# Performance work log

Hardware: AMD Instinct MI355X
Metric: run time of the kernel (lower is better)

## Reference

```python
"""Hybrid bidirectional encoder trunk (2 layers) with parallel head groups, applied to two request groups with shared weights.

Each layer: adaLN-modulated RMSNorm -> one combined input projection whose columns are split among
  A) multi-scale centred pooling mixer (4 channel groups, windows 2/4/8/16),
  B) LongNet-style dilated sliding-window attention (8 heads, patterns (128,1),(512,4),(2048,16), partial rotary),
  C) chunked gMLP spatial gating (4 head groups, 128x128 position-mixing matrices),
-> concatenation -> one output projection -> gated residual; then adaLN-modulated RMSNorm -> squared-ReLU MLP -> gated residual.
Final RMSNorm.

Inputs:  x_prompt (BATCH, SEQ, D_MODEL), x_sample (DEC_BATCH, DEC_SEQ, D_MODEL),
         c_prompt (BATCH, D_MODEL), c_sample (DEC_BATCH, D_MODEL), weights stacked over DEPTH.
Outputs: (y_prompt (BATCH, SEQ, D_MODEL), y_sample (DEC_BATCH, DEC_SEQ, D_MODEL)).
"""
import jax, jax.numpy as jnp
from jax import lax

D_MODEL = 1024
BATCH = 2
SEQ = 16384
DEPTH = 2
DEC_BATCH = 8
DEC_SEQ = 8192

HEAD_DIM = 64
POOL_WINDOWS = (2, 4, 8, 16)
POOL_GROUPS = len(POOL_WINDOWS)
POOL_WIDTH = D_MODEL // 4
POOL_GROUP_DIM = POOL_WIDTH // POOL_GROUPS
ATTN_WIDTH = D_MODEL // 2
ATTN_HEADS = ATTN_WIDTH // HEAD_DIM
DILATED_PATTERNS = ((128, 1), (512, 4), (2048, 16))
ROT_DIM = HEAD_DIM // 4
ROPE_THETA = 500000.0
SGU_WIDTH = D_MODEL // 4
SGU_GROUPS = 4
SGU_GROUP_DIM = SGU_WIDTH // SGU_GROUPS
SGU_CHUNK = 128
MIX_WIDTH = POOL_WIDTH + ATTN_WIDTH + SGU_WIDTH
PROJ_WIDTH = POOL_WIDTH + 3 * ATTN_WIDTH + 2 * SGU_WIDTH
D_FF = 4 * D_MODEL
N_MOD = 6
EPS = 1e-6
MASK_VALUE = -1e30


def rms_norm(x, g):
    xf = x.astype(jnp.float32)
    y = xf * lax.rsqrt(jnp.mean(xf * xf, axis=-1, keepdims=True) + EPS)
    return (y * g.astype(jnp.float32)).astype(x.dtype)


def pool_mixer(h, pool_w, pool_scale):
    """h (B,S,POOL_WIDTH): centred window mean minus token, per-group linear map, per-channel scale."""
    B, S, _ = h.shape
    hf = h.astype(jnp.float32).reshape(B, S, POOL_GROUPS, POOL_GROUP_DIM)
    cs = jnp.concatenate([jnp.zeros((B, 1, POOL_GROUPS, POOL_GROUP_DIM), jnp.float32),
                          jnp.cumsum(hf, axis=1)], axis=1)
    pos = jnp.arange(S)
    outs = []
    for g, win in enumerate(POOL_WINDOWS):
        lo = jnp.clip(pos - win // 2, 0, S)
        hi = jnp.clip(pos + win // 2, 0, S)
        win_sum = cs[:, hi, g] - cs[:, lo, g]
        cnt = (hi - lo).astype(jnp.float32)[None, :, None]
        outs.append(win_sum / cnt - hf[:, :, g])
    p = jnp.stack(outs, axis=2).astype(h.dtype)
    y = jnp.einsum('bsgc,gcd->bsgd', p, pool_w).reshape(B, S, POOL_WIDTH)
    return y * pool_scale


def partial_rotary(x, pos):
    """x (B,S,H,dh); rotate the first ROT_DIM dims of each head."""
    inv_freq = ROPE_THETA ** (-jnp.arange(0, ROT_DIM, 2, dtype=jnp.float32) / ROT_DIM)
    ang = pos.astype(jnp.float32)[:, None] * inv_freq[None, :]
    cos = jnp.cos(ang)[None, :, None, :]
    sin = jnp.sin(ang)[None, :, None, :]
    xf = x.astype(jnp.float32)
    x1 = xf[..., :ROT_DIM // 2]
    x2 = xf[..., ROT_DIM // 2:ROT_DIM]
    out = jnp.concatenate([x1 * cos - x2 * sin, x2 * cos + x1 * sin, xf[..., ROT_DIM:]], axis=-1)
    return out.astype(x.dtype)


def band_attention(q, k, v, half):
    """Banded attention |i-j| <= half over (N,L,H,dh) using query blocks of size `half`
    and keys from the previous, current and next block. Returns normalised output,
    row max and softmax denominator (all float32)."""
    N, L, H, dh = q.shape
    blk = half
    nb = -(-L // blk)
    Lp = nb * blk
    qb = jnp.pad(q, ((0, 0), (0, Lp - L), (0, 0), (0, 0))).reshape(N, nb, blk, H, dh)

    def neighbourhood(t):
        tb = jnp.pad(t, ((0, 0), (blk, Lp - L + blk), (0, 0), (0, 0))).reshape(N, nb + 2, blk, H, dh)
        return jnp.concatenate([tb[:, :-2], tb[:, 1:-1], tb[:, 2:]], axis=2)

    kb = neighbourhood(k)
    vb = neighbourhood(v)
    qpos = jnp.arange(Lp).reshape(nb, blk)
    kpos = jnp.arange(nb)[:, None] * blk - blk + jnp.arange(3 * blk)[None, :]
    valid = ((jnp.abs(qpos[:, :, None] - kpos[:, None, :]) <= half)
             & (kpos[:, None, :] >= 0) & (kpos[:, None, :] < L))
    s = jnp.einsum('nbqhd,nbkhd->nbhqk', qb, kb).astype(jnp.float32) * (dh ** -0.5)
    s = jnp.where(valid[None, :, None], s, MASK_VALUE)
    m = jnp.max(s, axis=-1)
    p = jnp.exp(s - m[..., None])
    l = jnp.sum(p, axis=-1)
    o = jnp.einsum('nbhqk,nbkhd->nbqhd', p, vb.astype(jnp.float32))
    o = o / jnp.transpose(l, (0, 1, 3, 2))[..., None]
    o = o.reshape(N, Lp, H, dh)[:, :L]
    m = jnp.transpose(m, (0, 1, 3, 2)).reshape(N, Lp, H)[:, :L]
    l = jnp.transpose(l, (0, 1, 3, 2)).reshape(N, Lp, H)[:, :L]
    return o, m, l


def dilated_attention(q, k, v):
    """LongNet mixture of dilations, bidirectional: for each (window, d) each query attends to
    offsets k*d, |k*d| <= window/2 (itself included); keys gathered by stride via residue folding.
    Pattern outputs combined weighted by their softmax denominators. q,k,v (B,S,H,dh)."""
    B, S, H, dh = q.shape
    outs, ms, ls = [], [], []
    for win, d in DILATED_PATTERNS:
        half = win // (2 * d)
        Ld = S // d

        def fold(t):
            return t.reshape(B, Ld, d, H, dh).transpose(0, 2, 1, 3, 4).reshape(B * d, Ld, H, dh)

        o, m, l = band_attention(fold(q), fold(k), fold(v), half)
        outs.append(o.reshape(B, d, Ld, H, dh).transpose(0, 2, 1, 3, 4).reshape(B, S, H, dh))
        ms.append(m.reshape(B, d, Ld, H).transpose(0, 2, 1, 3).reshape(B, S, H))
        ls.append(l.reshape(B, d, Ld, H).transpose(0, 2, 1, 3).reshape(B, S, H))
    m_all = jnp.stack(ms)
    wts = jnp.stack(ls) * jnp.exp(m_all - jnp.max(m_all, axis=0, keepdims=True))
    o = jnp.sum(wts[..., None] * jnp.stack(outs), axis=0) / jnp.sum(wts, axis=0)[..., None]
    return o


def spatial_gating(z, sgu_w, sgu_b):
    """z (B,S,2*SGU_WIDTH): u * (W_s norm(v) + b) within chunks of SGU_CHUNK positions, per head group."""
    B, S, _ = z.shape
    u, v = z[..., :SGU_WIDTH], z[..., SGU_WIDTH:]
    vf = v.astype(jnp.float32).reshape(B, S // SGU_CHUNK, SGU_CHUNK, SGU_GROUPS, SGU_GROUP_DIM)
    mu = jnp.mean(vf, axis=-1, keepdims=True)
    var = jnp.mean(jnp.square(vf - mu), axis=-1, keepdims=True)
    vn = ((vf - mu) * lax.rsqrt(var + EPS)).astype(z.dtype)
    vm = jnp.einsum('gpq,bnqgc->bnpgc', sgu_w, vn) + jnp.transpose(sgu_b)[None, None, :, :, None]
    return u * vm.reshape(B, S, SGU_WIDTH)


def mixer(h, w_in, pool_w, pool_scale, sgu_w, sgu_b, w_out):
    B, S, _ = h.shape
    z = h @ w_in
    o1 = POOL_WIDTH
    o2 = o1 + ATTN_WIDTH
    o3 = o2 + ATTN_WIDTH
    o4 = o3 + ATTN_WIDTH
    za, zq, zk, zv, zc = z[..., :o1], z[..., o1:o2], z[..., o2:o3], z[..., o3:o4], z[..., o4:]
    ya = pool_mixer(za, pool_w, pool_scale)
    pos = jnp.arange(S)
    q = partial_rotary(zq.reshape(B, S, ATTN_HEADS, HEAD_DIM), pos)
    k = partial_rotary(zk.reshape(B, S, ATTN_HEADS, HEAD_DIM), pos)
    v = zv.reshape(B, S, ATTN_HEADS, HEAD_DIM)
    yb = dilated_attention(q, k, v).astype(h.dtype).reshape(B, S, ATTN_WIDTH)
    yc = spatial_gating(jax.nn.gelu(zc), sgu_w, sgu_b)
    return jnp.concatenate([ya, yb, yc], axis=-1) @ w_out


def trunk(x, c, w_ada, b_ada, g_mix, g_mlp, w_in, pool_w, pool_scale, sgu_w, sgu_b,
          w_out, w_up, w_down, g_final):
    c_act = jax.nn.silu(c)
    for l in range(DEPTH):
        mod = (c_act @ w_ada[l] + b_ada[l])[:, None, :]
        sh1, sc1, gt1, sh2, sc2, gt2 = jnp.split(mod, N_MOD, axis=-1)
        h = rms_norm(x, g_mix[l]) * (1 + sc1) + sh1
        x = x + gt1 * mixer(h, w_in[l], pool_w[l], pool_scale[l], sgu_w[l], sgu_b[l], w_out[l])
        h = rms_norm(x, g_mlp[l]) * (1 + sc2) + sh2
        x = x + gt2 * (jnp.square(jax.nn.relu(h @ w_up[l])) @ w_down[l])
    return rms_norm(x, g_final)


def setup_inputs(seed: int = 0) -> dict:
    key = jax.random.key(seed)
    ks = jax.random.split(key, 20)
    f32 = jnp.float32
    nrm = lambda k, shape, s: jax.random.normal(k, shape, f32) * s
    return {
        "x_prompt": nrm(ks[0], (BATCH, SEQ, D_MODEL), 1.0),
        "x_sample": nrm(ks[1], (DEC_BATCH, DEC_SEQ, D_MODEL), 1.0),
        "c_prompt": nrm(ks[2], (BATCH, D_MODEL), 1.0),
        "c_sample": nrm(ks[3], (DEC_BATCH, D_MODEL), 1.0),
        "w_ada": nrm(ks[4], (DEPTH, D_MODEL, N_MOD * D_MODEL), 0.5 * D_MODEL ** -0.5),
        "b_ada": nrm(ks[5], (DEPTH, N_MOD * D_MODEL), 0.02),
        "g_mix": 1.0 + nrm(ks[6], (DEPTH, D_MODEL), 0.02),
        "g_mlp": 1.0 + nrm(ks[7], (DEPTH, D_MODEL), 0.02),
        "w_in": nrm(ks[8], (DEPTH, D_MODEL, PROJ_WIDTH), D_MODEL ** -0.5),
        "pool_w": nrm(ks[9], (DEPTH, POOL_GROUPS, POOL_GROUP_DIM, POOL_GROUP_DIM), POOL_GROUP_DIM ** -0.5),
        "pool_scale": 1.0 + nrm(ks[10], (DEPTH, POOL_WIDTH), 0.02),
        "sgu_w": nrm(ks[11], (DEPTH, SGU_GROUPS, SGU_CHUNK, SGU_CHUNK), SGU_CHUNK ** -0.5),
        "sgu_b": 1.0 + nrm(ks[12], (DEPTH, SGU_GROUPS, SGU_CHUNK), 0.02),
        "w_out": nrm(ks[13], (DEPTH, MIX_WIDTH, D_MODEL), MIX_WIDTH ** -0.5),
        "w_up": nrm(ks[14], (DEPTH, D_MODEL, D_FF), D_MODEL ** -0.5),
        "w_down": nrm(ks[15], (DEPTH, D_FF, D_MODEL), D_FF ** -0.5),
        "g_final": 1.0 + nrm(ks[16], (D_MODEL,), 0.02),
    }


def reference(x_prompt, x_sample, c_prompt, c_sample, w_ada, b_ada, g_mix, g_mlp, w_in, pool_w,
              pool_scale, sgu_w, sgu_b, w_out, w_up, w_down, g_final):
    y_prompt = trunk(x_prompt, c_prompt, w_ada, b_ada, g_mix, g_mlp, w_in, pool_w, pool_scale,
                     sgu_w, sgu_b, w_out, w_up, w_down, g_final)
    y_sample = trunk(x_sample, c_sample, w_ada, b_ada, g_mix, g_mlp, w_in, pool_w, pool_scale,
                     sgu_w, sgu_b, w_out, w_up, w_down, g_final)
    return (y_prompt, y_sample)
```

## Files before the change

kernel.hip:

```cpp
#include <hip/hip_runtime.h>
#include <hip/hip_cooperative_groups.h>
#include <cstdio>
#include <cstdint>
namespace cg = cooperative_groups;
__device__ __forceinline__ int opaque_tid() { int t = threadIdx.x; asm volatile("" : "+v"(t)); return t; }
namespace pg8 {
#define PG8_LAS __attribute__((address_space(3)))
typedef unsigned short bf16_t;
typedef short bf16x8 __attribute__((ext_vector_type(8)));
typedef float f32x4 __attribute__((ext_vector_type(4)));
typedef unsigned u32x4 __attribute__((ext_vector_type(4)));
constexpr int BM = 256, BK = 64, HALF = 128, HTB = HALF * BK * 2  , STAGE_BYTES = 8 * HTB, NXCD = 8, WGM = 8;

__host__ __device__ __forceinline__ int lds_byte(int r, int c) { const int st = (r >> 4) * 2 + (c >> 5), rr = r & 15, cc = c & 31, ob = rr * 64 + cc * 2; return st * 1024 + (ob ^ (((ob >> 9) & 1) << 5)); }
__host__ __device__ __forceinline__ void stage_rc(int b, int& R, int& C) { const int st = b / 1024, sb = b % 1024, swz = sb ^ (((sb >> 9) & 1) << 5); R = (st >> 1) * 16 + swz / 64; C = (st & 1) * 32 + (swz % 64) / 2; }
__host__ __device__ __forceinline__ int perm32(int rho) { const int n = rho >> 4, i = rho & 15; return 8 * (i >> 2) + 4 * n + (i & 3); }

struct Unit { int pm, pn; };
struct Gemm { const bf16_t* A; const bf16_t* Bt; int M, N, K; };

struct StaticOrder {
    int nM, nN, nwg, G, c, rev;
    __host__ __device__ void init(int M, int N, int G_, int c_, int rev_ = 0) { nM = M / BM; nN = N / BM; nwg = nM * nN; G = G_; c = c_; rev = rev_; }
    __host__ __device__ bool next(int i, Unit& u) const {
// ... 211 lines not shown
        for (int t = 0; t < nt; t += 2) {
            const bool last = (t == nt - 2);
            const char* a1 = cA + (size_t)(t + 1) * kstep;
            const char* a2 = last ? nA : cA + (size_t)(t + 2) * kstep; const char* b2 = last ? nB : cB + (size_t)(t + 2) * kstep;
            const char* a3 = a2 + kstep; const char* b3 = b2 + kstep;
            if (last && has_next) S.a_ready(nxt);
            if constexpr (SP2) {
            PG8_LDB(B0, 0, 0); PG8_LDB(B1, 0, 1); PG8_SCHED; PG8_LDA(At, 0, 0); PG8_STAGE(PG8_SA(1, 1), a1 + hstep, voffA);
            PG8_WAIT_V(8); PG8_WAIT_L(0); PG8_BAR; PG8_MMA(0, 0, At, B0); PG8_MMA(0, 1, At, B1); PG8_BAR; PG8_SCHED;
            PG8_LDA(At, 0, 1); PG8_STAGE(PG8_SB(0, 0), b2, voffB); PG8_STAGE(PG8_SB(0, 1), b2 + hstep, voffB); PG8_STAGE(PG8_SA(0, 0), a2, voffA);
            PG8_WAIT_V(8); PG8_WAIT_L(0); PG8_BAR; PG8_MMA(1, 0, At, B0); PG8_MMA(1, 1, At, B1); PG8_BAR; PG8_SCHED;
            PG8_LDB(B0, 1, 0); PG8_LDB(B1, 1, 1); PG8_SCHED; PG8_LDA(At, 1, 0); PG8_STAGE(PG8_SA(0, 1), a2 + hstep, voffA);
            PG8_WAIT_V(8); PG8_WAIT_L(0); PG8_BAR; PG8_MMA(0, 0, At, B0); PG8_MMA(0, 1, At, B1); PG8_BAR; PG8_SCHED;
            PG8_LDA(At, 1, 1); PG8_STAGE(PG8_SB(1, 0), b3, voffB); PG8_STAGE(PG8_SB(1, 1), b3 + hstep, voffB); PG8_STAGE(PG8_SA(1, 0), a3, voffA);
            PG8_WAIT_V(8); PG8_WAIT_L(0); PG8_BAR; PG8_MMA(1, 0, At, B0); PG8_MMA(1, 1, At, B1); PG8_BAR; PG8_SCHED;
            } else {
            PG8_LDB(B0, 0, 0); PG8_SCHED; PG8_LDA(At, 0, 0); PG8_STAGE(PG8_SA(1, 1), a1 + hstep, voffA);
            PG8_WAIT_L(8); PG8_BAR; PG8_WAIT_L(0); PG8_MMA(0, 0, At, B0); PG8_BAR; PG8_SCHED;
            PG8_LDB(B1, 0, 1); PG8_STAGE(PG8_SB(0, 0), b2, voffB);
            PG8_BAR; PG8_WAIT_L(0); PG8_MMA(0, 1, At, B1); PG8_BAR;
            PG8_LDA(At, 0, 1); PG8_STAGE(PG8_SA(0, 0), a2, voffA);
            PG8_BAR; PG8_WAIT_L(0); PG8_MMA(1, 0, At, B0); PG8_BAR; PG8_SCHED;
            PG8_STAGE(PG8_SB(0, 1), b2 + hstep, voffB);
            PG8_WAIT_V(6); PG8_BAR; PG8_MMA(1, 1, At, B1); PG8_BAR;
            PG8_LDB(B0, 1, 0); PG8_SCHED; PG8_LDA(At, 1, 0); PG8_STAGE(PG8_SA(0, 1), a2 + hstep, voffA);
            PG8_WAIT_L(8); PG8_BAR; PG8_WAIT_L(0); PG8_MMA(0, 0, At, B0); PG8_BAR; PG8_SCHED;
            PG8_LDB(B1, 1, 1); PG8_STAGE(PG8_SB(1, 0), b3, voffB);
            PG8_BAR; PG8_WAIT_L(0); PG8_MMA(0, 1, At, B1); PG8_BAR;
            PG8_LDA(At, 1, 1); PG8_STAGE(PG8_SA(1, 0), a3, voffA);
            PG8_BAR; PG8_WAIT_L(0); PG8_MMA(1, 0, At, B0); PG8_BAR; PG8_SCHED;
            PG8_STAGE(PG8_SB(1, 1), b3 + hstep, voffB);
            PG8_WAIT_V(6); PG8_BAR; PG8_MMA(1, 1, At, B1); PG8_BAR;
            }
        }
        if constexpr (ALIGN_EPI) { if (wr == 0) PG8_BAR; }
        if constexpr (!Epi::AFTER_DRAIN) { E(acc, cur, wr, wc, fr, fq); S.done(cur); }
        if (!has_next) break;
#pragma unroll
        for (int a = 0; a < 2; ++a)
#pragma unroll
            for (int b = 0; b < 2; ++b)
#pragma unroll
                for (int m = 0; m < 4; ++m)
#pragma unroll
                    for (int n = 0; n < 2; ++n) acc[a][b][m][n] = (f32x4){0.f, 0.f, 0.f, 0.f};
        cur = nxt; cA = nA; cB = nB; ++ui;
        if constexpr (ALIGN_EPI) { if (wr == 1) PG8_BAR; }
    }
    PG8_WAIT_V(0);
    if constexpr (!ALIGN_EPI) { if (wr == 0) PG8_BAR; }
    PG8_BAR;
    if constexpr (Epi::AFTER_DRAIN) { E.fused(acc, cur, wr, wc, fr, fq, lds, wid, lane); S.done(cur); }
#undef PG8_SA
#undef PG8_SB
#undef PG8_STAGE
#undef PG8_LDA
#undef PG8_LDB
#undef PG8_MMA
#undef PG8_WAIT_V
#undef PG8_WAIT_L
#undef PG8_BAR
#undef PG8_SCHED
}
}

#define LAS __attribute__((address_space(3)))
typedef unsigned short bf16_t;
typedef short bf16x8 __attribute__((ext_vector_type(8)));
typedef short bf16x4 __attribute__((ext_vector_type(4)));
typedef float f32x4 __attribute__((ext_vector_type(4)));
typedef float f32x2 __attribute__((ext_vector_type(2)));
typedef unsigned u32x4 __attribute__((ext_vector_type(4)));
typedef unsigned u32x2 __attribute__((ext_vector_type(2)));
typedef short v4i16_t __attribute__((ext_vector_type(4)));

constexpr int NW = 8, NTHR = 512;
constexpr int DM = 1024, TP = 32768, TT = 98304, PROJ = 2304, DFF = 4096, NB = 10;
constexpr float EPS = 1e-6f;
constexpr size_t MiB = 1u << 20;
constexpr size_t WS_WIN = 0, WS_WOUT = 9 * MiB, WS_WUP = 13 * MiB, WS_WDOWN = 29 * MiB;
constexpr size_t WS_MOD = 45 * MiB, WS_ROPE = 46 * MiB, WS_PWT = 47 * MiB, WS_SGUW = 47 * MiB + 512 * 1024;
constexpr size_t WS_ML2 = 48 * MiB, WS_ML3 = 54 * MiB;
constexpr size_t WS_SHW = 45 * MiB + 512 * 1024;
constexpr size_t WS_ROWSQ = 61 * MiB;
constexpr size_t WS_H = 64 * MiB, WS_OP2 = 64 * MiB, WS_OP3 = 160 * MiB;
constexpr size_t WS_U = 256 * MiB, WS_Z = 256 * MiB, WS_Y = 688 * MiB, WS_END = 1024 * MiB;
constexpr int LDS_BYTES = 147456;

struct Args {
    const float *x_p, *x_s, *c_p, *c_s, *w_ada, *b_ada, *g_mix, *g_mlp, *w_in, *pool_w, *pool_scale, *sgu_w, *sgu_b, *w_out, *w_up, *w_down, *g_final;
    float* out; unsigned char* ws; int ph_lo, ph_hi;
};

__device__ __forceinline__ unsigned pk_bf16(float lo, float hi) { return pg8::cvt_pk_bf16(lo, hi); }
__device__ __forceinline__ float bf_lo(unsigned w) { return __uint_as_float(w << 16); }
__device__ __forceinline__ float bf_hi(unsigned w) { return __uint_as_float(w & 0xffff0000u); }
__device__ __forceinline__ bf16x4 tr4(const LAS unsigned char* p) { return __builtin_bit_cast(bf16x4, __builtin_amdgcn_ds_read_tr16_b64_v4i16((LAS v4i16_t*)p)); }
__device__ __forceinline__ f32x4 mfma32(bf16x8 a, bf16x8 b, f32x4 c) { return __builtin_amdgcn_mfma_f32_16x16x32_bf16(a, b, c, 0, 0, 0); }
__device__ __forceinline__ f32x4 mfma16(bf16x4 a, bf16x4 b, f32x4 c) { return __builtin_amdgcn_mfma_f32_16x16x16bf16_1k(a, b, c, 0, 0, 0); }
__device__ __forceinline__ float wave_sum(float v) {
#pragma unroll
    for (int o = 1; o < 64; o <<= 1) v += __shfl_xor(v, o);
    return v;
}
__device__ __forceinline__ void row_info(int row, int& b, int& rb, int& S) {
    if (row < TP) { b = row >> 14; rb = b << 14; S = 16384; } else { const int q = (row - TP) >> 13; b = 2 + q; rb = TP + (q << 13); S = 8192; }
}

__device__ __forceinline__ unsigned f2bf(float f) { unsigned u = __builtin_bit_cast(unsigned, f); return (u + 0x7fffu + ((u >> 16) & 1u)) >> 16; }
__device__ __forceinline__ unsigned pk2(float lo, float hi) { return f2bf(lo) | (f2bf(hi) << 16); }
__device__ __forceinline__ void p0_transpose_item(const float* W, int K, int N, bf16_t* WT, LAS float* scr, int item, int lane) {
    const int nblk = N / 32, kb = item / nblk, nb = item % nblk, k0 = 64 * kb, n0 = 32 * nb;
#pragma unroll 8
    for (int i = 0; i < 32; ++i) { const int kk = 2 * i + (lane >> 5); scr[kk * 33 + (lane & 31)] = W[(size_t)(k0 + kk) * N + n0 + (lane & 31)]; }
    asm volatile("s_waitcnt lgkmcnt(0)" ::: "memory");
    const int c = lane & 7;
#pragma unroll
    for (int j = 0; j < 4; ++j) { const int n = (lane >> 3) + 8 * j; const LAS float* s = scr + (8 * c) * 33 + n;
        u32x4 o; o.x = pk2(s[0 * 33], s[1 * 33]); o.y = pk2(s[2 * 33], s[3 * 33]); o.z = pk2(s[4 * 33], s[5 * 33]); o.w = pk2(s[6 * 33], s[7 * 33]);
        *(u32x4*)(WT + (size_t)(n0 + n) * K + k0 + 8 * c) = o; }
    asm volatile("s_waitcnt lgkmcnt(0)" ::: "memory");
}
__device__ __forceinline__ void p0_prologue(const Args& A, LAS unsigned char* lds) {
    const int tid = opaque_tid(), lane = tid & 63, wave = tid >> 6, G = gridDim.x;
    unsigned char* ws = A.ws;
    {
        LAS float* cact = (LAS float*)lds;
        LAS float* red = (LAS float*)(lds + 40960);
        float* mod = (float*)(ws + WS_MOD);
        bool have = false;
        for (int it = blockIdx.x; it < 192; it += G) {
            if (!have) {
                for (int i = tid; i < NB * DM; i += NTHR) { const int b = i >> 10, k = i & 1023; const float c = (b < 2) ? A.c_p[b * DM + k] : A.c_s[(b - 2) * DM + k];
                    cact[i] = c / (1.0f + __expf(-c)); }
                have = true;
            }
            __syncthreads();
            const int l = it / 96, c0 = (it % 96) * 64, col = c0 + lane, kg = wave;
            float acc[NB];
#pragma unroll
            for (int b = 0; b < NB; ++b) acc[b] = 0.f;
            const float* wp = A.w_ada + ((size_t)l * DM + kg * 128) * 6144 + col;
#pragma unroll 4
            for (int k = 0; k < 128; ++k) { const float w = wp[(size_t)k * 6144];
#pragma unroll
                for (int b = 0; b < NB; ++b) acc[b] += cact[b * DM + kg * 128 + k] * w; }
#pragma unroll
            for (int b = 0; b < NB; ++b) red[(kg * NB + b) * 64 + lane] = acc[b];
            __syncthreads();
            for (int i = tid; i < NB * 64; i += NTHR) { const int b = i >> 6, cc = i & 63; float s = A.b_ada[(size_t)l * 6144 + c0 + cc];
#pragma unroll
                for (int g = 0; g < 8; ++g) s += red[(g * NB + b) * 64 + cc];
                mod[((size_t)l * NB + b) * 6144 + c0 + cc] = s; }
        }
        __syncthreads();
    }
    {
        LAS float* scr = (LAS float*)(lds + wave * 16384);
        const int gw = blockIdx.x * NW + wave, NGW = G * NW;
        constexpr int I_IN = (DM / 64) * (PROJ / 32), I_OUT = (DM / 64) * (DM / 32), I_UP = (DM / 64) * (DFF / 32), I_DN = (DFF / 64) * (DM / 32);
        constexpr int PER_L = I_IN + I_OUT + I_UP + I_DN;
        for (int it = gw; it < 2 * PER_L; it += NGW) {
            const int l = it / PER_L; int r = it % PER_L;
            if (r < I_IN) { p0_transpose_item(A.w_in + (size_t)l * DM * PROJ, DM, PROJ, (bf16_t*)(ws + WS_WIN) + (size_t)l * PROJ * DM, scr, r, lane); continue; } r -= I_IN;
            if (r < I_OUT) { p0_transpose_item(A.w_out + (size_t)l * DM * DM, DM, DM, (bf16_t*)(ws + WS_WOUT) + (size_t)l * DM * DM, scr, r, lane); continue; } r -= I_OUT;
            if (r < I_UP) { p0_transpose_item(A.w_up + (size_t)l * DM * DFF, DM, DFF, (bf16_t*)(ws + WS_WUP) + (size_t)l * DFF * DM, scr, r, lane); continue; } r -= I_UP;
            p0_transpose_item(A.w_down + (size_t)l * DFF * DM, DFF, DM, (bf16_t*)(ws + WS_WDOWN) + (size_t)l * DM * DFF, scr, r, lane);
        }
    }
    const int gt = blockIdx.x * NTHR + tid, NGT = G * NTHR;
    {
        float* rope = (float*)(ws + WS_ROPE);
        for (int e = gt; e < 16384 * 8; e += NGT) {
            const int pos = e >> 3, i = e & 7;
            float fi = 1.0f;
            fi = (i == 1) ? 0.1939227432012558f : fi; fi = (i == 2) ? 0.03760603070259094f : fi; fi = (i == 3) ? 0.007292664609849453f : fi; fi = (i == 4) ? 0.0014142135623842478f : fi;
            fi = (i == 5) ? 0.00027424818836152554f : fi; fi = (i == 6) ? 5.318296098266728e-05f : fi; fi = (i == 7) ? 1.0313386155758053e-05f : fi;
            const float angf = (float)pos * fi;
            const double ang = (double)angf;
            const double TWO_PI = 6.283185307179586476925286766559;
            const double r = ang - TWO_PI * rint(ang / TWO_PI);
            const double r2 = r * r;
            double sn = 0.0, cn = 0.0, ts = r, tc = 1.0;
#pragma unroll 1
            for (int k = 0; k < 14; ++k) { sn += ts; cn += tc; tc = -tc * r2 / (double)((2 * k + 1) * (2 * k + 2)); ts = -ts * r2 / (double)((2 * k + 2) * (2 * k + 3)); }
            rope[2 * e] = (float)cn; rope[2 * e + 1] = (float)sn;
        }
    }
    { float* rz = (float*)(ws + WS_ROWSQ) + TT; for (int e = gt; e < 4 * TT; e += NGT) rz[e] = 0.f; }
    {
        bf16_t* pwt = (bf16_t*)(ws + WS_PWT);
        for (int e = gt; e < 2 * 4 * 64 * 64; e += NGT) { const int c = e & 63, d = (e >> 6) & 63, lg = e >> 12; pwt[e] = (bf16_t)f2bf(A.pool_w[(size_t)lg * 4096 + c * 64 + d]); }
        bf16_t* sw = (bf16_t*)(ws + WS_SGUW);
        for (int e = gt; e < 2 * 4 * 128 * 128; e += NGT) sw[e] = (bf16_t)f2bf(A.sgu_w[e]);
    }
}

__device__ __forceinline__ void prep_phase(const float* xp, const float* xs, const float* g, const float* mod0, bf16_t* H, float* rowsq0, const float* mod, const bf16_t* win_t, const bf16_t* wup_t, float* shw) {
    const int tid = opaque_tid(), lane = tid & 63, wave = tid >> 6;
    const int gw = blockIdx.x * NW + wave, NGW = gridDim.x * NW;
    {
        for (int t = gw; t < 2 * 6400; t += NGW) {
            const int l = t / 6400, r = t - l * 6400; const bool up = (r >= 2304); const int n = up ? r - 2304 : r;
            const bf16_t* wrow = (up ? wup_t + (size_t)l * DFF * DM : win_t + (size_t)l * PROJ * DM) + (size_t)n * DM;
            const u32x4 w0 = *(const u32x4*)(wrow + 8 * lane), w1 = *(const u32x4*)(wrow + 512 + 8 * lane);
            const float wf[16] = {bf_lo(w0.x), bf_hi(w0.x), bf_lo(w0.y), bf_hi(w0.y), bf_lo(w0.z), bf_hi(w0.z), bf_lo(w0.w), bf_hi(w0.w),
                                  bf_lo(w1.x), bf_hi(w1.x), bf_lo(w1.y), bf_hi(w1.y), bf_lo(w1.z), bf_hi(w1.z), bf_lo(w1.w), bf_hi(w1.w)};
            const float* shb = mod + (size_t)l * NB * 6144 + (up ? 3072 : 0);
            float* dst = shw + (size_t)l * (NB * 6400) + (up ? NB * 2304 : 0);
            const int ldn = up ? 4096 : 2304;
#pragma unroll 2
            for (int b = 0; b < NB; ++b) {
                const float* sp = shb + (size_t)b * 6144;
                const f32x4 s0 = *(const f32x4*)(sp + 8 * lane), s1 = *(const f32x4*)(sp + 8 * lane + 4), s2 = *(const f32x4*)(sp + 512 + 8 * lane), s3 = *(const f32x4*)(sp + 512 + 8 * lane + 4);
                float a = (s0[0] * wf[0] + s0[1] * wf[1]) + (s0[2] * wf[2] + s0[3] * wf[3]) + (s1[0] * wf[4] + s1[1] * wf[5]) + (s1[2] * wf[6] + s1[3] * wf[7])
                        + (s2[0] * wf[8] + s2[1] * wf[9]) + (s2[2] * wf[10] + s2[3] * wf[11]) + (s3[0] * wf[12] + s3[1] * wf[13]) + (s3[2] * wf[14] + s3[3] * wf[15]);
                a = wave_sum(a);
                if (lane == 0) dst[(size_t)b * ldn + n] = a;
            }
        }
    }
    const int per = (TT + NGW - 1) / NGW;
    const int r0 = gw * per, r1 = (r0 + per < TT) ? r0 + per : TT;
    int curb = -1; f32x4 gs[4];
    for (int row = r0; row < r1; ++row) {
        int b, rb, S; row_info(row, b, rb, S);
        if (b != curb) { curb = b;
#pragma unroll
            for (int j = 0; j < 4; ++j) { const int c = 4 * lane + 256 * j; gs[j] = *(const f32x4*)(g + c) * (*(const f32x4*)(mod0 + (size_t)b * 6144 + 1024 + c) + 1.0f); } }
        const float* xr = (row < TP) ? xp + (size_t)row * DM : xs + (size_t)(row - TP) * DM;
        f32x4 v[4]; float s = 0.f;
#pragma unroll
        for (int j = 0; j < 4; ++j) { v[j] = *(const f32x4*)(xr + 4 * lane + 256 * j); s += (v[j].x * v[j].x + v[j].y * v[j].y) + (v[j].z * v[j].z + v[j].w * v[j].w); }
        s = wave_sum(s);
        if (lane == 0) rowsq0[row] = s;
        bf16_t* hr = H + (size_t)row * DM;
#pragma unroll
        for (int j = 0; j < 4; ++j) { const f32x4 o = v[j] * gs[j]; u32x2 w; w.x = pk_bf16(o.x, o.y); w.y = pk_bf16(o.z, o.w); *(u32x2*)(hr + 4 * lane + 256 * j) = w; }
    }
}
__device__ __forceinline__ void final_norm_phase(float* X, const bf16_t* H, const float* rowsq) {
    const int tid = opaque_tid(), lane = tid & 63, wave = tid >> 6;
    const int gw = blockIdx.x * NW + wave, NGW = gridDim.x * NW;
    const int per = (TT + NGW - 1) / NGW;
    const int r0 = gw * per, r1 = (r0 + per < TT) ? r0 + per : TT;
    for (int row = r0; row < r1; ++row) {
        float* xr = X + (size_t)row * DM; const bf16_t* hr = H + (size_t)row * DM;
        const float r = 1.0f / sqrtf(rowsq[row] * (1.0f / DM) + EPS);
#pragma unroll
        for (int j = 0; j < 2; ++j) { const u32x4 hv = *(const u32x4*)(hr + 8 * lane + 512 * j);
            *(f32x4*)(xr + 8 * lane + 512 * j) = (f32x4){bf_lo(hv.x), bf_hi(hv.x), bf_lo(hv.y), bf_hi(hv.y)} * r;
            *(f32x4*)(xr + 8 * lane + 512 * j + 4) = (f32x4){bf_lo(hv.z), bf_hi(hv.z), bf_lo(hv.w), bf_hi(hv.w)} * r; }
    }
}

constexpr int KSTR = 144, VSTR = 160, ATT_V_OFF = 256 * KSTR;
struct AttnCur { int qtok, f0, Ld; };
__device__ __forceinline__ void attn_load(const bf16_t* Z, int au, int d, int tid, u32x4 (&kr)[4], u32x4 (&vr)[4], bf16x8 (&qf)[2], AttnCur& c, int& hh) {
    const int lane = tid & 63, w = tid >> 6, fr = lane & 15, fq = lane >> 4;
    const int h = au & 7, blk = au >> 3;
    int b, rb, S; row_info(blk * 128, b, rb, S);
    const int lb = (blk * 128 - rb) >> 7, nfb = S / (128 * d);
    const int rho = lb / nfb, f0 = (lb % nfb) * 128, Ld = S / d;
#pragma unroll
    for (int it = 0; it < 4; ++it) {
        const int idx = tid + NTHR * it, row = idx >> 3, ch = idx & 7, fk = f0 - 64 + row;
        u32x4 kv = {0u, 0u, 0u, 0u}, vv = {0u, 0u, 0u, 0u};
        if (fk >= 0 && fk < Ld) { const bf16_t* zr = Z + (size_t)(rb + fk * d + rho) * PROJ + h * 64 + ch * 8; kv = *(const u32x4*)(zr + 768); vv = *(const u32x4*)(zr + 1280); }
        kr[it] = kv; vr[it] = vv;
    }
    c.qtok = rb + (f0 + 16 * w + fr) * d + rho; c.f0 = f0; c.Ld = Ld; hh = h;
// ... 484 lines not shown
    bf16x8 wf[2][4]; f32x4 sc[4];
#pragma unroll
    for (int kk = 0; kk < 2; ++kk)
#pragma unroll
        for (int dd = 0; dd < 4; ++dd) wf[kk][dd] = *(const bf16x8*)(pwt + (size_t)(g * 64 + 16 * dd + fr) * 64 + 32 * kk + 8 * fq);
#pragma unroll
    for (int dd = 0; dd < 4; ++dd) sc[dd] = *(const f32x4*)(pscale + g * 64 + 16 * dd + 4 * fq);
    for (; tile < NU; tile += G) {
#pragma unroll
        for (int it = 0; it < 9; ++it) { const int idx = tid + NTHR * it, row = idx >> 5, ch = idx & 31; *(LAS u32x4*)(lds + row * PSTR + ch * 16) = pr[it]; }
        __syncthreads();
        { const int tn = (tile + G < NU) ? tile + G : tile; pool_load(Z, tn, tid, pr); }
        int b, rb, S; row_info(tile * 128, b, rb, S);
        if (g == 0) pool_tiles<0>(lds, Y, wf, sc, S, rb, tile, half, fr, fq);
        else if (g == 1) pool_tiles<1>(lds, Y, wf, sc, S, rb, tile, half, fr, fq);
        else if (g == 2) pool_tiles<2>(lds, Y, wf, sc, S, rb, tile, half, fr, fq);
        else pool_tiles<3>(lds, Y, wf, sc, S, rb, tile, half, fr, fq);
        __syncthreads();
    }
}
__device__ __forceinline__ void sgu_load(const bf16_t* Z, int un, int tid, u32x4 (&vr)[2], u32x2 (&uv)[4]) {
    const int tile = un >> 2, g = un & 3, lane = tid & 63, w = tid >> 6, fr = lane & 15, fq = lane >> 4;
#pragma unroll
    for (int it = 0; it < 2; ++it) { const int idx = tid + NTHR * it, row = idx >> 3, ch = idx & 7; vr[it] = *(const u32x4*)(Z + (size_t)(tile * 128 + row) * PROJ + 2048 + g * 64 + ch * 8); }
#pragma unroll
    for (int cc = 0; cc < 4; ++cc) uv[cc] = *(const u32x2*)(Z + (size_t)(tile * 128 + 16 * w + fr) * PROJ + 1792 + g * 64 + 16 * cc + 4 * fq);
}
__device__ __forceinline__ void sgu_phase(LAS unsigned char* lds, const bf16_t* Z, bf16_t* Y, const bf16_t* sw, const float* sb) {
    const int tid = opaque_tid(), lane = tid & 63, w = tid >> 6, fr = lane & 15, fq = lane >> 4, G = gridDim.x;
    constexpr int NU = 3072;
    int un = blockIdx.x;
    if (un >= NU) return;
    u32x4 vr[2]; u32x2 un_uv[4];
    sgu_load(Z, un, tid, vr, un_uv);
    int gcur = -1; u32x2 wlo[4], whi[4]; float bias = 0.f;
    for (; un < NU; un += G) {
        const int tile = un >> 2, g = un & 3, t0 = tile * 128;
        if (g != gcur) { gcur = g;
            const bf16_t* wrow = sw + (size_t)(g * 128 + 16 * w + fr) * 128 + 4 * fq;
#pragma unroll
            for (int ks = 0; ks < 4; ++ks) { wlo[ks] = *(const u32x2*)(wrow + 32 * ks); whi[ks] = *(const u32x2*)(wrow + 32 * ks + 16); }
            bias = sb[g * 128 + 16 * w + fr]; }
#pragma unroll
        for (int it = 0; it < 2; ++it) {
            const int idx = tid + NTHR * it, row = idx >> 3, ch = idx & 7;
            const u32x4 v = vr[it];
            float x[8] = {bf_lo(v.x), bf_hi(v.x), bf_lo(v.y), bf_hi(v.y), bf_lo(v.z), bf_hi(v.z), bf_lo(v.w), bf_hi(v.w)};
            float s = ((x[0] + x[1]) + (x[2] + x[3])) + ((x[4] + x[5]) + (x[6] + x[7]));
            s += __shfl_xor(s, 1); s += __shfl_xor(s, 2); s += __shfl_xor(s, 4);
            const float mu = s * (1.0f / 64.0f);
            float q = 0.f;
#pragma unroll
            for (int i = 0; i < 8; ++i) { x[i] -= mu; q += x[i] * x[i]; }
            q += __shfl_xor(q, 1); q += __shfl_xor(q, 2); q += __shfl_xor(q, 4);
            const float rstd = 1.0f / sqrtf(q * (1.0f / 64.0f) + EPS);
            u32x4 o; o.x = pk_bf16(x[0] * rstd, x[1] * rstd); o.y = pk_bf16(x[2] * rstd, x[3] * rstd); o.z = pk_bf16(x[4] * rstd, x[5] * rstd); o.w = pk_bf16(x[6] * rstd, x[7] * rstd);
            *(LAS u32x4*)(lds + row * VSTR + ch * 16) = o;
        }
        __syncthreads();
        const int token = t0 + 16 * w + fr;
        u32x2 uv[4];
#pragma unroll
        for (int cc = 0; cc < 4; ++cc) uv[cc] = un_uv[cc];
        { const int nn = (un + G < NU) ? un + G : un; sgu_load(Z, nn, tid, vr, un_uv); }
        f32x4 acc[4];
#pragma unroll
        for (int cc = 0; cc < 4; ++cc) acc[cc] = (f32x4){0.f, 0.f, 0.f, 0.f};
        const int tg = lane >> 4, tq = (lane >> 2) & 3, tp = lane & 3;
        const LAS unsigned char* vb = lds + (4 * tg + tq) * VSTR + tp * 8;
#pragma unroll
        for (int ks = 0; ks < 4; ++ks) {
            const u32x4 ww = {wlo[ks].x, wlo[ks].y, whi[ks].x, whi[ks].y};
            const bf16x8 wf = __builtin_bit_cast(bf16x8, ww);
#pragma unroll
            for (int cc = 0; cc < 4; ++cc) { const bf16x4 lo = tr4(vb + (32 * ks) * VSTR + cc * 32), hi = tr4(vb + (32 * ks + 16) * VSTR + cc * 32);
                const bf16x8 vf = {lo[0], lo[1], lo[2], lo[3], hi[0], hi[1], hi[2], hi[3]}; acc[cc] = mfma32(vf, wf, acc[cc]); }
        }
#pragma unroll
        for (int cc = 0; cc < 4; ++cc) {
            u32x2 o; o.x = pk_bf16((acc[cc][0] + bias) * bf_lo(uv[cc].x), (acc[cc][1] + bias) * bf_hi(uv[cc].x)); o.y = pk_bf16((acc[cc][2] + bias) * bf_lo(uv[cc].y), (acc[cc][3] + bias) * bf_hi(uv[cc].y));
            *(u32x2*)(Y + (size_t)token * DM + 768 + g * 64 + 16 * cc + 4 * fq) = o; }
        __syncthreads();
    }
}

constexpr int N_PHASES = 15;
__global__ void __launch_bounds__(NTHR, 2) fwd_kernel(Args A) {
    extern __shared__ __attribute__((aligned(16))) unsigned char lds_raw[];
    LAS unsigned char* lds = (LAS unsigned char*)lds_raw;
    cg::grid_group grid = cg::this_grid();
    unsigned char* ws = A.ws;
    const int G = gridDim.x;
    bf16_t* H = (bf16_t*)(ws + WS_H); bf16_t* Zb = (bf16_t*)(ws + WS_Z); bf16_t* Yb = (bf16_t*)(ws + WS_Y); bf16_t* Ub = (bf16_t*)(ws + WS_U);
    bf16_t* OP2 = (bf16_t*)A.out; bf16_t* OP3 = (bf16_t*)A.out + (size_t)TT * 512;
    f32x2* ML2 = (f32x2*)(ws + WS_ML2); f32x2* ML3 = (f32x2*)(ws + WS_ML3);
    const float* mod = (const float*)(ws + WS_MOD);
    const int lo = A.ph_lo, hi = A.ph_hi;
#ifndef PHMASK
#define PHMASK 0x1FF
#endif
#define PM(i) (((PHMASK) >> (i)) & 1)
#ifndef REP_N1
#define REP_N1 1
#endif
#ifndef REP_G1
#define REP_G1 1
#endif
#ifndef REP_MA
#define REP_MA 1
#endif
#ifndef REP_MB
#define REP_MB 1
#endif
#ifndef REP_G3
#define REP_G3 1
#endif
#define IN(k) (lo <= (k) && (k) < hi)
#define SEAM(k) do { if (IN(k) && IN((k) + 1)) grid.sync(); } while (0)
    if (PM(0) && IN(0)) { p0_prologue(A, lds); }
    SEAM(0);
    float* rowsq = (float*)(ws + WS_ROWSQ); float* shw = (float*)(ws + WS_SHW);
    if (PM(1) && IN(1)) prep_phase(A.x_p, A.x_s, A.g_mix, mod, H, rowsq, mod, (const bf16_t*)(ws + WS_WIN), (const bf16_t*)(ws + WS_WUP), shw);
    SEAM(1);
    for (int l = 0; l < 2; ++l) {
        const int pb = 2 + 6 * l;
        const float* modl = mod + (size_t)l * NB * 6144;
        const float* shwl = shw + (size_t)l * (NB * 6400);
        if (PM(2) && IN(pb + 0)) for (int rep = 0; rep < REP_G1; ++rep) {
            pg8::Gemm g{H, (const bf16_t*)(ws + WS_WIN) + (size_t)l * PROJ * DM, TT, PROJ, DM}; pg8::StaticOrder S; S.init(TT, PROJ, G, (int)blockIdx.x);
            pg8::EpiZ E{Zb, (const float*)(ws + WS_ROPE), rowsq + (size_t)(2 * l) * TT, shwl};
            pg8::gemm_phase<pg8::EpiZ, pg8::StaticOrder, true, true>(lds, g, S, E);
        }
        SEAM(pb + 0);
        if (PM(3) && IN(pb + 1)) for (int rep = 0; rep < REP_MA; ++rep) {
            const bf16_t* pwt = (const bf16_t*)(ws + WS_PWT) + (size_t)l * 4 * 4096; const bf16_t* sw = (const bf16_t*)(ws + WS_SGUW) + (size_t)l * 4 * 16384;
            attn2_phase<false>(lds, Zb, OP3, ML3, OP2, ML2, nullptr);
            sgu_phase(lds, Zb, Yb, sw, A.sgu_b + l * 512);
            pool_phase(lds, Zb, Yb, pwt, A.pool_scale + l * 256);
        }
        SEAM(pb + 1);
        if (PM(4) && IN(pb + 2)) for (int rep = 0; rep < REP_MB; ++rep) {
            attn2_phase<true>(lds, Zb, OP3, ML3, OP2, ML2, Yb);
        }
        SEAM(pb + 2);
        if (PM(5) && IN(pb + 3)) {
            pg8::Gemm g{Yb, (const bf16_t*)(ws + WS_WOUT) + (size_t)l * DM * DM, TT, DM, DM}; pg8::StaticOrder S; S.init(TT, DM, G, (int)blockIdx.x);
            pg8::EpiRes E{A.x_p, A.x_s, H, A.g_mix + l * DM, modl + 1024, modl + 2048, H, A.g_mlp + l * DM, modl + 4096, rowsq + (size_t)(2 * l + 1) * TT};
            pg8::gemm_phase<pg8::EpiRes, pg8::StaticOrder, true, true>(lds, g, S, E);
        }
        SEAM(pb + 3);
        if (PM(6) && IN(pb + 4)) for (int rep = 0; rep < REP_G3; ++rep) {
            pg8::Gemm g{H, (const bf16_t*)(ws + WS_WUP) + (size_t)l * DFF * DM, TT, DFF, DM}; pg8::StaticOrder S; S.init(TT, DFF, G, (int)blockIdx.x);
            pg8::EpiRelu2 E{Ub, DFF, rowsq + (size_t)(2 * l + 1) * TT, shwl + NB * 2304};
            pg8::gemm_phase<pg8::EpiRelu2, pg8::StaticOrder, true, true>(lds, g, S, E);
        }
        SEAM(pb + 4);
        if (PM(7) && IN(pb + 5)) {
            pg8::Gemm g{Ub, (const bf16_t*)(ws + WS_WDOWN) + (size_t)l * DM * DFF, TT, DM, DFF}; pg8::StaticOrder S; S.init(TT, DM, G, (int)blockIdx.x, 1);
            pg8::EpiRes E{A.x_p, A.x_s, H, A.g_mlp + l * DM, modl + 4096, modl + 5120, H, (l == 0) ? A.g_mix + DM : A.g_final, (l == 0) ? mod + (size_t)NB * 6144 + 1024 : (const float*)nullptr, rowsq + (size_t)(2 * l + 2) * TT};
            pg8::gemm_phase<pg8::EpiRes, pg8::StaticOrder, true, true>(lds, g, S, E);
        }
        SEAM(pb + 5);
    }
    if (PM(8) && IN(14)) final_norm_phase(A.out, H, rowsq + (size_t)4 * TT);
#undef IN
#undef SEAM
}

#ifndef MK_SPLIT
#define MK_SPLIT 0
#endif
extern "C" void kernel_launch(void* const* d_in, const int* in_sizes, int n_in, void* d_out, int out_size, void* d_ws, size_t ws_size, hipStream_t stream) {
    static int grid = 0;
    if (grid == 0) {
        if (n_in != 17 || out_size != TT * DM || ws_size < WS_END) { fprintf(stderr, "kernel_launch: unexpected shapes: n_in %d out %d ws %zu\n", n_in, out_size, ws_size); grid = -1; return; }
        int dev = 0, cus = 0, per_cu = 0;
        hipGetDevice(&dev); hipDeviceGetAttribute(&cus, hipDeviceAttributeMultiprocessorCount, dev);
        if (hipFuncSetAttribute((const void*)fwd_kernel, hipFuncAttributeMaxDynamicSharedMemorySize, LDS_BYTES) != hipSuccess) { fprintf(stderr, "kernel_launch: hipFuncSetAttribute failed\n"); grid = -1; return; }
        if (hipOccupancyMaxActiveBlocksPerMultiprocessor(&per_cu, (const void*)fwd_kernel, NTHR, LDS_BYTES) != hipSuccess || per_cu < 1) { fprintf(stderr, "kernel_launch: occupancy query gave %d\n", per_cu); per_cu = 1; }
        (void)hipGetLastError();
        grid = cus * per_cu;
    }
    if (grid < 0) return;
    Args a{};
    a.x_p = (const float*)d_in[0]; a.x_s = (const float*)d_in[1]; a.c_p = (const float*)d_in[2]; a.c_s = (const float*)d_in[3]; a.w_ada = (const float*)d_in[4]; a.b_ada = (const float*)d_in[5];
    a.g_mix = (const float*)d_in[6]; a.g_mlp = (const float*)d_in[7]; a.w_in = (const float*)d_in[8]; a.pool_w = (const float*)d_in[9]; a.pool_scale = (const float*)d_in[10];
    a.sgu_w = (const float*)d_in[11]; a.sgu_b = (const float*)d_in[12]; a.w_out = (const float*)d_in[13]; a.w_up = (const float*)d_in[14]; a.w_down = (const float*)d_in[15]; a.g_final = (const float*)d_in[16];
    a.out = (float*)d_out; a.ws = (unsigned char*)d_ws;
#if MK_SPLIT
    for (int p = 0; p < N_PHASES; ++p) { a.ph_lo = p; a.ph_hi = p + 1; hipLaunchKernelGGL(fwd_kernel, dim3(grid), dim3(NTHR), LDS_BYTES, stream, a); }
#else
    a.ph_lo = 0; a.ph_hi = N_PHASES;
    void* args[] = {&a};
    hipError_t e = hipLaunchCooperativeKernel((const void*)fwd_kernel, dim3(grid), dim3(NTHR), args, LDS_BYTES, stream);
    if (e != hipSuccess) fprintf(stderr, "cooperative launch failed: %s (grid %d)\n", hipGetErrorString(e), grid);
#endif
}
```

Before: 5.881 ms.

## Replace cooperative grid.sync with hierarchical per-XCD atomic barrier between phases

```diff
diff --git a/kernel.hip b/kernel.hip
--- a/kernel.hip
+++ b/kernel.hip
@@ -317,6 +317,7 @@
 constexpr size_t WS_MOD = 45 * MiB, WS_ROPE = 46 * MiB, WS_PWT = 47 * MiB, WS_SGUW = 47 * MiB + 512 * 1024;
 constexpr size_t WS_ML2 = 48 * MiB, WS_ML3 = 54 * MiB;
 constexpr size_t WS_SHW = 45 * MiB + 512 * 1024;
+constexpr size_t WS_BAR = 63 * MiB;
 constexpr size_t WS_ROWSQ = 61 * MiB;
 constexpr size_t WS_H = 64 * MiB, WS_OP2 = 64 * MiB, WS_OP3 = 160 * MiB;
 constexpr size_t WS_U = 256 * MiB, WS_Z = 256 * MiB, WS_Y = 688 * MiB, WS_END = 1024 * MiB;
@@ -422,6 +423,7 @@
             rope[2 * e] = (float)cn; rope[2 * e + 1] = (float)sn;
         }
     }
+    if (blockIdx.x == 0) { unsigned* bz = (unsigned*)(ws + WS_BAR); for (int e = tid; e < 3456; e += NTHR) bz[e] = 0u; }
     { float* rz = (float*)(ws + WS_ROWSQ) + TT; for (int e = gt; e < 4 * TT; e += NGT) rz[e] = 0.f; }
     {
         bf16_t* pwt = (bf16_t*)(ws + WS_PWT);
@@ -1072,6 +1074,74 @@
             *(u32x2*)(Y + (size_t)token * DM + 768 + g * 64 + 16 * cc + 4 * fq) = o; }
         __syncthreads();
     }
+}
+
+#define XB_TMO      128
+#define XB_XCNT(j)  (256  + 64 * (j))
+#define XB_XSUB(j)  (1280 + 64 * (j))
+#define XB_XGEN(j)  (2304 + 64 * (j))
+#define XB_TOP      3328
+#define XB_TOPGEN   3392
+#define XCD_BAR_WORDS 3456
+#define XB_SPIN_CAP (1u << 18)
+
+__device__ __forceinline__ unsigned xb_ld(unsigned* p)              { return __hip_atomic_load(p, __ATOMIC_RELAXED, __HIP_MEMORY_SCOPE_AGENT); }
+__device__ __forceinline__ unsigned xb_add(unsigned* p, unsigned v) { return __hip_atomic_fetch_add(p, v, __ATOMIC_RELAXED, __HIP_MEMORY_SCOPE_AGENT); }
+__device__ __forceinline__ unsigned xb_xcc_id() { return (unsigned)__builtin_amdgcn_s_getreg((3 << 11) | 20) & 0xFu; }
+#define XB_SPIN(cond, bar) do { unsigned _sp = 0; while (cond) { __builtin_amdgcn_s_sleep(1); \
+    if ((++_sp & 255u) == 0u) { if (xb_ld(&(bar)[XB_TMO])) break; if (_sp > XB_SPIN_CAP) { atomicAdd(&(bar)[XB_TMO], 1u); break; } } } } while (0)
+
+struct XcdBarrier {
+    unsigned* bar; unsigned x;
+    volatile LAS unsigned* st;
+};
+
+__device__ __forceinline__ XcdBarrier xcd_barrier_post(unsigned* bar, volatile LAS unsigned* st) {
+    XcdBarrier b; b.bar = bar; b.x = xb_xcc_id(); b.st = st;
+    if (threadIdx.x == 0) (void)xb_add(&bar[XB_XCNT(b.x)], 1u);
+    return b;
+}
+__device__ __forceinline__ void xcd_barrier_complete(unsigned* bar, unsigned x, unsigned& nloc, unsigned& nx) {
+    const unsigned G = gridDim.x * gridDim.y * gridDim.z;
+    unsigned sum, cnt, mine, sp = 0u;
+    for (;;) {
+        sum = 0u; cnt = 0u; mine = 0u;
+#pragma unroll
+        for (unsigned j = 0; j < 16; ++j) { const unsigned c = xb_ld(&bar[XB_XCNT(j)]); sum += c; cnt += (c > 0u) ? 1u : 0u; mine = (j == x) ? c : mine; }
+        if (sum == G) break;
+        __builtin_amdgcn_s_sleep(1);
+        if ((++sp & 255u) == 0u) { if (xb_ld(&bar[XB_TMO])) break; if (sp > XB_SPIN_CAP) { atomicAdd(&bar[XB_TMO], 1u); break; } }
+    }
+    nloc = mine > 0u ? mine : 1u; nx = cnt > 0u ? cnt : 1u;
+}
+
+__device__ __forceinline__ void xcd_barrier(const XcdBarrier& b) {
+    asm volatile("s_waitcnt vmcnt(0)" ::: "memory");
+    __syncthreads();
+    if (threadIdx.x == 0) {
+        unsigned* bar = b.bar;
+        __builtin_amdgcn_s_waitcnt(0);
+        unsigned nloc = b.st[0], nx = b.st[1];
+        if (nloc == 0u) { xcd_barrier_complete(bar, b.x, nloc, nx); b.st[0] = nloc; b.st[1] = nx; }
+        const unsigned old = xb_add(&bar[XB_XSUB(b.x)], 1u);
+        const unsigned gen = old / nloc;
+        if (old + 1u == (gen + 1u) * nloc) {
+            __builtin_amdgcn_fence(__ATOMIC_RELEASE, "agent");
+            asm volatile("s_waitcnt vmcnt(0)" ::: "memory");
+            const unsigned og = xb_add(&bar[XB_TOP], 1u);
+            const unsigned tg = og / nx;
+            if (og + 1u == (tg + 1u) * nx) xb_add(&bar[XB_TOPGEN], 1u);
+            else XB_SPIN(xb_ld(&bar[XB_TOPGEN]) == tg, bar);
+            __builtin_amdgcn_fence(__ATOMIC_ACQUIRE, "agent");
+            xb_add(&bar[XB_XGEN(b.x)], 1u);
+            asm volatile("s_waitcnt vmcnt(0)" ::: "memory");
+        } else {
+            XB_SPIN(xb_ld(&bar[XB_XGEN(b.x)]) == gen, bar);
+            __builtin_amdgcn_fence(__ATOMIC_ACQUIRE, "agent");
+            asm volatile("s_waitcnt vmcnt(0)" ::: "memory");
+        }
+    }
+    __syncthreads();
 }
 
 constexpr int N_PHASES = 15;
@@ -1106,7 +1176,11 @@
 #define REP_G3 1
 #endif
 #define IN(k) (lo <= (k) && (k) < hi)
-#define SEAM(k) do { if (IN(k) && IN((k) + 1)) grid.sync(); } while (0)
+    volatile LAS unsigned* xb_st = (volatile LAS unsigned*)(lds + 131072 + 64);
+    if (threadIdx.x < 2) xb_st[threadIdx.x] = 0u;
+    __syncthreads();
+    XcdBarrier xbar; xbar.bar = (unsigned*)(ws + WS_BAR); xbar.x = 0; xbar.st = xb_st;
+#define SEAM(k) do { if (IN(k) && IN((k) + 1)) { if ((k) == 0) { grid.sync(); xbar = xcd_barrier_post((unsigned*)(ws + WS_BAR), xb_st); } else xcd_barrier(xbar); } } while (0)
     if (PM(0) && IN(0)) { p0_prologue(A, lds); }
     SEAM(0);
     float* rowsq = (float*)(ws + WS_ROWSQ); float* shw = (float*)(ws + WS_SHW);
```

After: 5.723 ms. 1.03x faster.
